# Optimization experiments

Hardware: AMD Instinct MI355X
Metric: run time of the kernel (lower is better)

Reference implementation:

```python
"""Hybrid macaron residual block with two parallel token mixers merged by per-channel sigmoid gates.

Per layer (pre-RMSNorm everywhere, plain residual adds):
  x <- x + 1/2 * SwiGLU_1(RMSNorm(x))
  h  = RMSNorm(x); one combined input projection h @ w_in whose columns are split into
       [conv GLU input | q | k | v (3 dilation head groups) | conv gate | attention gate]
       branch A: Conformer convolution module (GLU -> causal depthwise conv w=31 -> LayerNorm -> swish -> pointwise)
       branch B: causal LongNet-style dilated sliding-window attention with ALiBi,
                 head groups (window, dilation) = (128,1), (512,4), (2048,16); group outputs for the
                 same head slot merged by their softmax denominators, then projected to D_MODEL
  x <- x + W_o( sigmoid(g_A) * A + sigmoid(g_B) * B )
  x <- x + 1/2 * SwiGLU_2(RMSNorm(x))
final RMSNorm.
Input x: (BATCH, SEQ, D_MODEL) float32. Output: (BATCH, SEQ, D_MODEL).
"""
import jax, jax.numpy as jnp
from jax import lax
import numpy as np

D_MODEL = 1024
BATCH = 8
SEQ = 4096
DEPTH = 1

CONV_CH = D_MODEL
CONV_WIDTH = 31
HEAD_DIM = 128
HEADS_PER_GROUP = 4
ATTN_GROUPS = ((128, 1), (512, 4), (2048, 16))
N_GROUPS = len(ATTN_GROUPS)
N_ATTN_HEADS = HEADS_PER_GROUP * N_GROUPS
ATTN_WIDTH = N_ATTN_HEADS * HEAD_DIM
ATTN_OUT_WIDTH = HEADS_PER_GROUP * HEAD_DIM
BLOCK = 128
D_FF = 2816
EPS = 1e-6
IN_WIDTH = 2 * CONV_CH + 3 * ATTN_WIDTH + 2 * D_MODEL


def _alibi_slopes():
    h = np.arange(1, N_ATTN_HEADS + 1, dtype=np.float32)
    return np.power(np.float32(2.0), -8.0 * h / np.float32(N_ATTN_HEADS)).astype(np.float32)


def rmsnorm(x, g):
    xf = x.astype(jnp.float32)
    y = xf * lax.rsqrt(jnp.mean(xf * xf, axis=-1, keepdims=True) + EPS)
    return (y * g.astype(jnp.float32)).astype(x.dtype)


def swiglu_ffn(h, w_gate, w_up, w_down):
    return (jax.nn.silu(h @ w_gate) * (h @ w_up)) @ w_down


def conformer_conv(u, dw_kernel, dw_bias, ln_gain, ln_bias, w_out):
    a, b = jnp.split(u, 2, axis=-1)
    z = a * jax.nn.sigmoid(b)
    z = lax.conv_general_dilated(
        z, dw_kernel[:, None, :], window_strides=(1,),
        padding=[(CONV_WIDTH - 1, 0)],
        dimension_numbers=('NWC', 'WIO', 'NWC'),
        feature_group_count=CONV_CH) + dw_bias
    zf = z.astype(jnp.float32)
    mu = jnp.mean(zf, axis=-1, keepdims=True)
    var = jnp.mean(jnp.square(zf - mu), axis=-1, keepdims=True)
    zf = (zf - mu) * lax.rsqrt(var + EPS) * ln_gain.astype(jnp.float32) + ln_bias.astype(jnp.float32)
    z = jax.nn.silu(zf).astype(u.dtype)
    return z @ w_out


def dilated_group_attention(q, k, v, slopes, window, dilation):
    """Causal dilated sliding window: query t attends to t - dilation*j, j = 0..window/dilation.
    q, k, v: (B, S, H, E); slopes: (H,). Returns normalised output (B, S, H, E) and
    log softmax denominator (B, S, H) in float32."""
    B, S, H, E = q.shape
    span = window // dilation
    chunk = dilation * BLOCK
    s_pad = -(-S // chunk) * chunk
    L = s_pad // dilation
    nb = L // BLOCK

    def to_blocks(t):
        t = jnp.pad(t, ((0, 0), (0, s_pad - S), (0, 0), (0, 0)))
        t = t.reshape(B, L, dilation, H, E)
        t = t.transpose(0, 3, 2, 1, 4)
        return t.reshape(B, H, dilation, nb, BLOCK, E)

    def with_prev(t):
        prev = jnp.pad(t[:, :, :, :-1], ((0, 0), (0, 0), (0, 0), (1, 0), (0, 0), (0, 0)))
        return jnp.concatenate([prev, t], axis=4)

    qb = to_blocks(q)
    kc = with_prev(to_blocks(k))
    vc = with_prev(to_blocks(v))

    scores = jnp.einsum('bhrnqe,bhrnke->bhrnqk', qb, kc).astype(jnp.float32) * (E ** -0.5)
    qi = jnp.arange(BLOCK)[:, None]
    ki = jnp.arange(2 * BLOCK)[None, :]
    steps = BLOCK + qi - ki
    in_band = (steps >= 0) & (steps <= span)
    first_block = (jnp.arange(nb) == 0)[:, None, None]
    valid = in_band[None] & ~(first_block & (ki < BLOCK)[None])
    bias = -slopes[:, None, None] * (dilation * steps).astype(jnp.float32)
    scores = scores + bias[None, :, None, None]
    scores = jnp.where(valid[None, None, None], scores, -jnp.inf)
    m = jnp.max(scores, axis=-1, keepdims=True)
    p = jnp.exp(scores - m)
    denom = jnp.sum(p, axis=-1, keepdims=True)
    out = jnp.einsum('bhrnqk,bhrnke->bhrnqe', p.astype(vc.dtype), vc).astype(jnp.float32) / denom
    lse = (m + jnp.log(denom))[..., 0]

    out = out.astype(q.dtype).reshape(B, H, dilation, L, E).transpose(0, 3, 2, 1, 4)
    out = out.reshape(B, s_pad, H, E)[:, :S]
    lse = lse.reshape(B, H, dilation, L).transpose(0, 3, 2, 1).reshape(B, s_pad, H)[:, :S]
    return out, lse


def setup_inputs(seed: int = 0) -> dict:
    key = jax.random.key(seed)
    ks = jax.random.split(key, 24)

    def w(k, shape, fan_in):
        return jax.random.normal(k, shape, jnp.float32) * (fan_in ** -0.5)

    def gain(k, shape):
        return 1.0 + 0.02 * jax.random.normal(k, shape, jnp.float32)

    def small(k, shape):
        return 0.02 * jax.random.normal(k, shape, jnp.float32)

    Lr = DEPTH
    return {
        "x": jax.random.normal(ks[0], (BATCH, SEQ, D_MODEL), jnp.float32),
        "ffn1_norm": gain(ks[1], (Lr, D_MODEL)),
        "ffn1_w_gate": w(ks[2], (Lr, D_MODEL, D_FF), D_MODEL),
        "ffn1_w_up": w(ks[3], (Lr, D_MODEL, D_FF), D_MODEL),
        "ffn1_w_down": w(ks[4], (Lr, D_FF, D_MODEL), D_FF),
        "mix_norm": gain(ks[5], (Lr, D_MODEL)),
        "w_in": w(ks[6], (Lr, D_MODEL, IN_WIDTH), D_MODEL),
        "conv_dw_kernel": w(ks[7], (Lr, CONV_WIDTH, CONV_CH), CONV_WIDTH),
        "conv_dw_bias": small(ks[8], (Lr, CONV_CH)),
        "conv_ln_gain": gain(ks[9], (Lr, CONV_CH)),
        "conv_ln_bias": small(ks[10], (Lr, CONV_CH)),
        "conv_w_out": w(ks[11], (Lr, CONV_CH, D_MODEL), CONV_CH),
        "attn_w_out": w(ks[12], (Lr, ATTN_OUT_WIDTH, D_MODEL), ATTN_OUT_WIDTH),
        "w_o": w(ks[13], (Lr, D_MODEL, D_MODEL), D_MODEL),
        "ffn2_norm": gain(ks[14], (Lr, D_MODEL)),
        "ffn2_w_gate": w(ks[15], (Lr, D_MODEL, D_FF), D_MODEL),
        "ffn2_w_up": w(ks[16], (Lr, D_MODEL, D_FF), D_MODEL),
        "ffn2_w_down": w(ks[17], (Lr, D_FF, D_MODEL), D_FF),
        "final_norm": gain(ks[18], (D_MODEL,)),
    }


def reference(x, ffn1_norm, ffn1_w_gate, ffn1_w_up, ffn1_w_down, mix_norm, w_in,
              conv_dw_kernel, conv_dw_bias, conv_ln_gain, conv_ln_bias, conv_w_out,
              attn_w_out, w_o, ffn2_norm, ffn2_w_gate, ffn2_w_up, ffn2_w_down, final_norm):
    B, S, _ = x.shape
    slopes = jnp.asarray(_alibi_slopes())
    split_at = [2 * CONV_CH,
                2 * CONV_CH + ATTN_WIDTH,
                2 * CONV_CH + 2 * ATTN_WIDTH,
                2 * CONV_CH + 3 * ATTN_WIDTH,
                2 * CONV_CH + 3 * ATTN_WIDTH + D_MODEL]
    for l in range(DEPTH):
        x = x + 0.5 * swiglu_ffn(rmsnorm(x, ffn1_norm[l]), ffn1_w_gate[l], ffn1_w_up[l], ffn1_w_down[l])

        h = rmsnorm(x, mix_norm[l])
        proj = h @ w_in[l]
        u_conv, q, k, v, g_conv, g_attn = jnp.split(proj, split_at, axis=-1)

        y_conv = conformer_conv(u_conv, conv_dw_kernel[l], conv_dw_bias[l],
                                conv_ln_gain[l], conv_ln_bias[l], conv_w_out[l])

        q = q.reshape(B, S, N_GROUPS, HEADS_PER_GROUP, HEAD_DIM)
        k = k.reshape(B, S, N_GROUPS, HEADS_PER_GROUP, HEAD_DIM)
        v = v.reshape(B, S, N_GROUPS, HEADS_PER_GROUP, HEAD_DIM)
        outs, lses = [], []
        for gi, (window, dilation) in enumerate(ATTN_GROUPS):
            o_g, lse_g = dilated_group_attention(
                q[:, :, gi], k[:, :, gi], v[:, :, gi],
                slopes[gi * HEADS_PER_GROUP:(gi + 1) * HEADS_PER_GROUP], window, dilation)
            outs.append(o_g)
            lses.append(lse_g)
        outs = jnp.stack(outs, axis=0)
        lam = jax.nn.softmax(jnp.stack(lses, axis=0), axis=0)
        attn = jnp.sum(lam[..., None].astype(outs.dtype) * outs, axis=0)
        y_attn = attn.reshape(B, S, ATTN_OUT_WIDTH) @ attn_w_out[l]

        mixed = jax.nn.sigmoid(g_conv) * y_conv + jax.nn.sigmoid(g_attn) * y_attn
        x = x + mixed @ w_o[l]

        x = x + 0.5 * swiglu_ffn(rmsnorm(x, ffn2_norm[l]), ffn2_w_gate[l], ffn2_w_up[l], ffn2_w_down[l])
    return rmsnorm(x, final_norm)
```

## Files before the change

kernel.hip:

```cpp
#include <hip/hip_runtime.h>
#include <cstdio>
#include <cstdint>
namespace pg8 {
#define PG8_LAS __attribute__((address_space(3)))
typedef unsigned short bf16_t;
typedef short bf16x8 __attribute__((ext_vector_type(8)));
typedef float f32x4 __attribute__((ext_vector_type(4)));
typedef unsigned u32x4 __attribute__((ext_vector_type(4)));
constexpr int BM = 256, BK = 64, HALF = 128, HTB = HALF * BK * 2  , STAGE_BYTES = 8 * HTB, NXCD = 8, WGM = 8;

__host__ __device__ __forceinline__ int lds_byte(int r, int c) { const int st = (r >> 4) * 2 + (c >> 5), rr = r & 15, cc = c & 31, ob = rr * 64 + cc * 2; return st * 1024 + (ob ^ (((ob >> 9) & 1) << 5)); }
__host__ __device__ __forceinline__ void stage_rc(int b, int& R, int& C) { const int st = b / 1024, sb = b % 1024, swz = sb ^ (((sb >> 9) & 1) << 5); R = (st >> 1) * 16 + swz / 64; C = (st & 1) * 32 + (swz % 64) / 2; }
__host__ __device__ __forceinline__ int perm32(int rho) { const int n = rho >> 4, i = rho & 15; return 8 * (i >> 2) + 4 * n + (i & 3); }

struct Unit { int pm, pn; };
struct Gemm { const bf16_t* A; const bf16_t* Bt; int M, N, K; };

struct StaticOrder {
    int nM, nN, nwg, G, c;
    __host__ __device__ void init(int M, int N, int G_, int c_) { nM = M / BM; nN = N / BM; nwg = nM * nN; G = G_; c = c_; }
    __host__ __device__ bool next(int i, Unit& u) const {
        const long L = (long)i * G + c; if (L >= nwg) return false;
        int wgid = (int)L; { const int q = nwg / NXCD, r = nwg % NXCD, xcd = wgid % NXCD, off = wgid / NXCD; wgid = (xcd < r ? xcd * (q + 1) : r * (q + 1) + (xcd - r) * q) + off; }
        const int nig = WGM * nN, gid = wgid / nig, fm = gid * WGM, gsz = (nM - fm) < WGM ? (nM - fm) : WGM;
// ... 169 lines not shown
            if constexpr (SP2) {
            PG8_LDB(B0, 0, 0); PG8_LDB(B1, 0, 1); PG8_SCHED; PG8_LDA(At, 0, 0); PG8_STAGE(PG8_SA(1, 1), a1 + hstep, voffA);
            PG8_WAIT_V(8); PG8_WAIT_L(0); PG8_BAR; PG8_MMA(0, 0, At, B0); PG8_MMA(0, 1, At, B1); PG8_BAR; PG8_SCHED;
            PG8_LDA(At, 0, 1); PG8_STAGE(PG8_SB(0, 0), b2, voffB); PG8_STAGE(PG8_SB(0, 1), b2 + hstep, voffB); PG8_STAGE(PG8_SA(0, 0), a2, voffA);
            PG8_WAIT_V(8); PG8_WAIT_L(0); PG8_BAR; PG8_MMA(1, 0, At, B0); PG8_MMA(1, 1, At, B1); PG8_BAR; PG8_SCHED;
            PG8_LDB(B0, 1, 0); PG8_LDB(B1, 1, 1); PG8_SCHED; PG8_LDA(At, 1, 0); PG8_STAGE(PG8_SA(0, 1), a2 + hstep, voffA);
            PG8_WAIT_V(8); PG8_WAIT_L(0); PG8_BAR; PG8_MMA(0, 0, At, B0); PG8_MMA(0, 1, At, B1); PG8_BAR; PG8_SCHED;
            PG8_LDA(At, 1, 1); PG8_STAGE(PG8_SB(1, 0), b3, voffB); PG8_STAGE(PG8_SB(1, 1), b3 + hstep, voffB); PG8_STAGE(PG8_SA(1, 0), a3, voffA);
            PG8_WAIT_V(8); PG8_WAIT_L(0); PG8_BAR; PG8_MMA(1, 0, At, B0); PG8_MMA(1, 1, At, B1); PG8_BAR; PG8_SCHED;
            } else {
            PG8_LDB(B0, 0, 0); PG8_SCHED; PG8_LDA(At, 0, 0); PG8_STAGE(PG8_SA(1, 1), a1 + hstep, voffA);
            PG8_WAIT_L(8); PG8_BAR; PG8_WAIT_L(0); PG8_MMA(0, 0, At, B0); PG8_BAR; PG8_SCHED;
            PG8_LDB(B1, 0, 1); PG8_STAGE(PG8_SB(0, 0), b2, voffB);
            PG8_BAR; PG8_WAIT_L(0); PG8_MMA(0, 1, At, B1); PG8_BAR;
            PG8_LDA(At, 0, 1); PG8_STAGE(PG8_SA(0, 0), a2, voffA);
            PG8_BAR; PG8_WAIT_L(0); PG8_MMA(1, 0, At, B0); PG8_BAR; PG8_SCHED;
            PG8_STAGE(PG8_SB(0, 1), b2 + hstep, voffB);
            PG8_WAIT_V(6); PG8_BAR; PG8_MMA(1, 1, At, B1); PG8_BAR;
            PG8_LDB(B0, 1, 0); PG8_SCHED; PG8_LDA(At, 1, 0); PG8_STAGE(PG8_SA(0, 1), a2 + hstep, voffA);
            PG8_WAIT_L(8); PG8_BAR; PG8_WAIT_L(0); PG8_MMA(0, 0, At, B0); PG8_BAR; PG8_SCHED;
            PG8_LDB(B1, 1, 1); PG8_STAGE(PG8_SB(1, 0), b3, voffB);
            PG8_BAR; PG8_WAIT_L(0); PG8_MMA(0, 1, At, B1); PG8_BAR;
            PG8_LDA(At, 1, 1); PG8_STAGE(PG8_SA(1, 0), a3, voffA);
            PG8_BAR; PG8_WAIT_L(0); PG8_MMA(1, 0, At, B0); PG8_BAR; PG8_SCHED;
            PG8_STAGE(PG8_SB(1, 1), b3 + hstep, voffB);
            PG8_WAIT_V(6); PG8_BAR; PG8_MMA(1, 1, At, B1); PG8_BAR;
            }
        }
        if constexpr (ALIGN_EPI) { if (wr == 0) PG8_BAR; }
        if constexpr (!Epi::AFTER_DRAIN) { E(acc, cur, wr, wc, fr, fq); S.done(cur); }
        if (!has_next) break;
#pragma unroll
        for (int a = 0; a < 2; ++a)
#pragma unroll
            for (int b = 0; b < 2; ++b)
#pragma unroll
                for (int m = 0; m < 4; ++m)
#pragma unroll
                    for (int n = 0; n < 2; ++n) acc[a][b][m][n] = (f32x4){0.f, 0.f, 0.f, 0.f};
        cur = nxt; cA = nA; cB = nB; ++ui;
        if constexpr (ALIGN_EPI) { if (wr == 1) PG8_BAR; }
    }
    PG8_WAIT_V(0);
    if constexpr (!ALIGN_EPI) { if (wr == 0) PG8_BAR; }
    PG8_BAR;
    if constexpr (Epi::AFTER_DRAIN) { E.fused(acc, cur, wr, wc, fr, fq, lds, wid, lane); S.done(cur); }
#undef PG8_SA
#undef PG8_SB
#undef PG8_STAGE
#undef PG8_LDA
#undef PG8_LDB
#undef PG8_MMA
#undef PG8_WAIT_V
#undef PG8_WAIT_L
#undef PG8_BAR
#undef PG8_SCHED
}
}

#include <hip/hip_cooperative_groups.h>
namespace cg = cooperative_groups;
using pg8::sigmoid_f; using pg8::bf_lo; using pg8::bf_hi;
#define LAS __attribute__((address_space(3)))
typedef unsigned short bf16;
typedef unsigned v4u __attribute__((ext_vector_type(4)));
typedef unsigned v2u __attribute__((ext_vector_type(2)));
typedef float f32x4 __attribute__((ext_vector_type(4)));
typedef float f32x2 __attribute__((ext_vector_type(2)));
typedef short bf16x8 __attribute__((ext_vector_type(8)));
typedef short v4i16_t __attribute__((ext_vector_type(4)));

constexpr int NWAVES = 8, NTHREADS = 512;
constexpr int SEQ = 4096, BATCH = 8, M = BATCH * SEQ, D = 1024, FF = 2816, NIN = 8704, AW = 1536, CW = 31;
constexpr float EPS = 1e-6f;
constexpr size_t MiB = 1u << 20;
constexpr size_t WS_CTL = 0;
constexpr size_t WS_WGU1 = 1 * MiB, WS_WD1 = 12 * MiB, WS_WGU2 = 18 * MiB, WS_WD2 = 29 * MiB, WS_WIN = 35 * MiB, WS_WC = 52 * MiB, WS_WA = 54 * MiB, WS_WO = 55 * MiB;
constexpr size_t WS_H = 58 * MiB;
constexpr size_t WS_ZC = 122 * MiB;
constexpr size_t WS_Q = 186 * MiB;
constexpr size_t WS_K = 282 * MiB;
constexpr size_t WS_V = 378 * MiB;
constexpr size_t WS_LSE = 474 * MiB;
constexpr size_t WS_ATT = 476 * MiB;
constexpr size_t WS_ZG = WS_K;
constexpr size_t WS_G = WS_K;
constexpr size_t WS_T1 = WS_K + 128 * MiB;
constexpr size_t WS_MIX = WS_H;
constexpr size_t WS_A1 = WS_Q;
constexpr size_t WS_END = 508 * MiB;
static_assert(WS_T1 + 64 * MiB <= WS_LSE && WS_A1 + (size_t)M * FF * 2 <= WS_LSE, "ws map");

constexpr int LDS_BYTES = 147456;

__device__ __forceinline__ float wave_sum(float v) {
#pragma unroll
    for (int o = 1; o < 64; o <<= 1) v += __shfl_xor(v, o);
    return v;
}
__device__ __forceinline__ unsigned pk2(float lo, float hi) { return pg8::cvt_pk_bf16(lo, hi); }

__device__ __forceinline__ int dst_row(int map, int n) {
    if (map == 3) { if (n < 1024) map = 1; else if (n < 2048) { map = 2; n -= 1024; } else map = 0; }
    if (map == 0) return n;
    return 256 * (n >> 7) + (n & 127) + (map == 2 ? 128 : 0);
}
__device__ __forceinline__ void transpose_item(const float* W, int K, int N, bf16* WT, int map, LAS float* scr, int item, int lane) {
    const int nblk = N / 32, kb = item / nblk, nb = item % nblk, k0 = 64 * kb, n0 = 32 * nb;
    float wv[32];
#pragma unroll
    for (int i = 0; i < 32; ++i) wv[i] = W[(size_t)(k0 + 2 * i + (lane >> 5)) * N + n0 + (lane & 31)];
#pragma unroll
    for (int i = 0; i < 32; ++i) scr[(2 * i + (lane >> 5)) * 33 + (lane & 31)] = wv[i];
    asm volatile("s_waitcnt lgkmcnt(0)" ::: "memory");
    const int c = lane & 7; const int r0 = dst_row(map, n0);
#pragma unroll
    for (int j = 0; j < 4; ++j) { const int n = (lane >> 3) + 8 * j; const LAS float* s = scr + (8 * c) * 33 + n;
        v4u o; o.x = pk2(s[0 * 33], s[1 * 33]); o.y = pk2(s[2 * 33], s[3 * 33]); o.z = pk2(s[4 * 33], s[5 * 33]); o.w = pk2(s[6 * 33], s[7 * 33]);
        *(v4u*)(WT + (size_t)(r0 + n) * K + k0 + 8 * c) = o; }
    asm volatile("s_waitcnt lgkmcnt(0)" ::: "memory");
}

template <bool OUT_BF16> __device__ __forceinline__ void rms_rows(const float* X, const float* gain, void* out, int gw, int NGW, int lane) {
    f32x4 gv[4];
#pragma unroll
    for (int j = 0; j < 4; ++j) gv[j] = ((const f32x4*)gain)[lane + 64 * j];
    for (int m0 = gw * 4; m0 < M; m0 += NGW * 4) {
        f32x4 v[4][4]; float s[4];
#pragma unroll
        for (int r = 0; r < 4; ++r) { const f32x4* xr = (const f32x4*)(X + (size_t)(m0 + r) * D) + lane;
#pragma unroll
            for (int j = 0; j < 4; ++j) v[r][j] = xr[64 * j]; }
#pragma unroll
        for (int r = 0; r < 4; ++r) { float a = 0.f;
#pragma unroll
            for (int j = 0; j < 4; ++j) a += (v[r][j].x * v[r][j].x + v[r][j].y * v[r][j].y) + (v[r][j].z * v[r][j].z + v[r][j].w * v[r][j].w);
            s[r] = a; }
#pragma unroll
        for (int o = 1; o < 64; o <<= 1) {
#pragma unroll
            for (int r = 0; r < 4; ++r) s[r] += __shfl_xor(s[r], o); }
#pragma unroll
        for (int r = 0; r < 4; ++r) { const float rstd = 1.0f / sqrtf(s[r] * (1.0f / D) + EPS);
            if (OUT_BF16) { v2u* o8 = (v2u*)((bf16*)out + (size_t)(m0 + r) * D) + lane;
#pragma unroll
                for (int j = 0; j < 4; ++j) { v2u w; w.x = pk2(v[r][j].x * rstd * gv[j].x, v[r][j].y * rstd * gv[j].y); w.y = pk2(v[r][j].z * rstd * gv[j].z, v[r][j].w * rstd * gv[j].w); o8[64 * j] = w; }
            } else { f32x4* o = (f32x4*)((float*)out + (size_t)(m0 + r) * D) + lane;
#pragma unroll
                for (int j = 0; j < 4; ++j) o[64 * j] = v[r][j] * rstd * gv[j]; } }
    }
}

constexpr int CT = 16;
__device__ __forceinline__ void conv_phase(const bf16* Zg, const float* dwk, const float* dwb, const float* lng, const float* lnb, bf16* ZC, LAS float* red, int blk, int G) {
    const int tid = threadIdx.x, lane = tid & 63, wave = tid >> 6, c = 2 * tid;
    float w0[CW], w1[CW];
#pragma unroll
    for (int j = 0; j < CW; ++j) { const f32x2 t = *(const f32x2*)(dwk + j * D + c); w0[j] = t.x; w1[j] = t.y; }
    const f32x2 bb = *(const f32x2*)(dwb + c), gg = *(const f32x2*)(lng + c), lb = *(const f32x2*)(lnb + c);
    for (int tile = blk; tile < M / CT; tile += G) {
        const int t0 = tile * CT, s0 = t0 & (SEQ - 1);
        float z0[CT + CW - 1], z1[CT + CW - 1];
#pragma unroll
        for (int i = 0; i < CT + CW - 1; ++i) { const bool valid = (s0 + i - (CW - 1)) >= 0; unsigned pk = 0u;
            if (valid) pk = *(const unsigned*)(Zg + (size_t)(t0 + i - (CW - 1)) * D + c);
            z0[i] = bf_lo(pk); z1[i] = bf_hi(pk); }
        float o0[CT], o1[CT];
#pragma unroll
        for (int t = 0; t < CT; ++t) { float a0 = bb.x, a1 = bb.y;
#pragma unroll
            for (int j = 0; j < CW; ++j) { a0 += w0[j] * z0[t + j]; a1 += w1[j] * z1[t + j]; }
            o0[t] = a0; o1[t] = a1; }
#pragma unroll
        for (int t = 0; t < CT; ++t) { const float s1 = wave_sum(o0[t] + o1[t]), s2 = wave_sum(o0[t] * o0[t] + o1[t] * o1[t]);
            if (lane == 0) { red[(2 * t) * 8 + wave] = s1; red[(2 * t + 1) * 8 + wave] = s2; } }
        __syncthreads();
        unsigned* outp = (unsigned*)(ZC + (size_t)t0 * D + c);
#pragma unroll
        for (int t = 0; t < CT; ++t) {
            const f32x4 a = *(const LAS f32x4*)(red + (2 * t) * 8), b = *(const LAS f32x4*)(red + (2 * t) * 8 + 4);
            const f32x4 p = *(const LAS f32x4*)(red + (2 * t + 1) * 8), q = *(const LAS f32x4*)(red + (2 * t + 1) * 8 + 4);
            const float s1 = ((a.x + a.y) + (a.z + a.w)) + ((b.x + b.y) + (b.z + b.w)), s2 = ((p.x + p.y) + (p.z + p.w)) + ((q.x + q.y) + (q.z + q.w));
            const float mu = s1 * (1.0f / D); const float var = fmaxf(s2 * (1.0f / D) - mu * mu, 0.f); const float rstd = 1.0f / sqrtf(var + EPS);
            float y0 = (o0[t] - mu) * rstd * gg.x + lb.x, y1 = (o1[t] - mu) * rstd * gg.y + lb.y;
            y0 = y0 * sigmoid_f(y0); y1 = y1 * sigmoid_f(y1);
            outp[(size_t)t * (D / 2)] = pk2(y0, y1); }
        __syncthreads();
    }
}

constexpr int VROW = 272;
constexpr int ATT_UNITS = BATCH * 12 * 32;
__device__ __forceinline__ v4i16_t tr16(const LAS unsigned char* p) { return __builtin_amdgcn_ds_read_tr16_b64_v4i16((LAS v4i16_t*)p); }
struct AttnPre { v4u k[4], v[4]; bf16x8 q[4]; };
struct AttnIdx { size_t row0; int hg, dsh, n; };
__device__ __forceinline__ AttnIdx attn_decode(int unit) {
    AttnIdx x; const int bh = unit >> 5, j = unit & 31; x.hg = bh % 12; const int gi = x.hg >> 2;
    x.dsh = 2 * gi; const int nbsh = 5 - x.dsh;
    x.n = j & ((1 << nbsh) - 1);
    x.row0 = (size_t)bh * SEQ + (size_t)j * 128; return x;
}
constexpr int ATT_HB = 128 * VROW;
constexpr int ATT_KOFF = 0, ATT_VOFF = 2 * ATT_HB;
__device__ __forceinline__ void attn_load_kv(AttnPre& p, const bf16* K, const bf16* V, size_t r0, int tid) {
#pragma unroll
    for (int i = 0; i < 4; ++i) { const size_t off = r0 * 128 + (size_t)(tid + 512 * i) * 8; p.k[i] = *(const v4u*)(K + off); p.v[i] = *(const v4u*)(V + off); }
}
__device__ __forceinline__ void attn_load(AttnPre& p, const bf16* Q, const bf16* K, const bf16* V, int unit, int tid, int w, int lq, int g) {
    const AttnIdx x = attn_decode(unit);
    attn_load_kv(p, K, V, x.row0, tid);
#pragma unroll
    for (int s = 0; s < 4; ++s) p.q[s] = *(const bf16x8*)(Q + (x.row0 + 16 * w + lq) * 128 + 32 * s + 8 * g);
}
__device__ __forceinline__ void attn_stage(LAS unsigned char* lds, const AttnPre& p, int half, int tid) {
#pragma unroll
    for (int i = 0; i < 4; ++i) { const int cidx = tid + 512 * i, row = cidx >> 4, ch = cidx & 15;
        *(LAS v4u*)(lds + ATT_KOFF + half * ATT_HB + row * VROW + ch * 16) = p.k[i]; *(LAS v4u*)(lds + ATT_VOFF + half * ATT_HB + row * VROW + ch * 16) = p.v[i]; }
}
__device__ __forceinline__ void attn_compute(LAS unsigned char* lds, const bf16x8 (&qf)[4], bf16* O, float* LSE, int unit, int f, int lane, int w, int lq, int g) {
    const AttnIdx x = attn_decode(unit); const int hg = x.hg, n = x.n;
    int rowT[9];
#pragma unroll
    for (int T = 0; T < 9; ++T) { const int kk0 = 16 * w + 16 * T; rowT[T] = ((((kk0 >> 7) ^ f) & 1) << 7) + (kk0 & 127); }
    f32x4 st[9];
    const LAS unsigned char* kb = lds + ATT_KOFF + lq * VROW + 16 * g;
#pragma unroll
    for (int T = 0; T < 9; ++T) { f32x4 a = (f32x4){0.f, 0.f, 0.f, 0.f}; const LAS unsigned char* kp = kb + rowT[T] * VROW;
#pragma unroll
        for (int s = 0; s < 4; ++s) { const bf16x8 kf = *(const LAS bf16x8*)(kp + 64 * s); a = __builtin_amdgcn_mfma_f32_16x16x32_bf16(kf, qf[s], a, 0, 0, 0); }
        st[T] = a; }
    const float slope2 = __builtin_amdgcn_exp2f(-(float)(8 * (hg + 1)) * (1.0f / 12.0f)) * (float)(1 << x.dsh) * 1.4426950408889634f;
    float mx = -__builtin_inff();
#pragma unroll
    for (int T = 0; T < 9; ++T)
#pragma unroll
        for (int reg = 0; reg < 4; ++reg) { const int steps = 128 + lq - 16 * T - 4 * g - reg, ki = 16 * w + 16 * T + 4 * g + reg;
            const bool valid = (steps >= 0) && (steps <= 128) && (n > 0 || ki >= 128);
            const float v = valid ? st[T][reg] - slope2 * (float)steps : -__builtin_inff(); st[T][reg] = v; mx = fmaxf(mx, v); }
    mx = fmaxf(mx, __shfl_xor(mx, 16)); mx = fmaxf(mx, __shfl_xor(mx, 32));
    float sum = 0.f;
#pragma unroll
    for (int T = 0; T < 9; ++T)
#pragma unroll
        for (int reg = 0; reg < 4; ++reg) { const float p = __builtin_amdgcn_exp2f(st[T][reg] - mx); st[T][reg] = p; sum += p; }
    sum += __shfl_xor(sum, 16); sum += __shfl_xor(sum, 32);
    bf16x8 pf[5];
#pragma unroll
    for (int u = 0; u < 5; ++u) { v4u t; t.x = pk2(st[2 * u][0], st[2 * u][1]); t.y = pk2(st[2 * u][2], st[2 * u][3]);
        if (u < 4) { t.z = pk2(st[2 * u + 1][0], st[2 * u + 1][1]); t.w = pk2(st[2 * u + 1][2], st[2 * u + 1][3]); } else { t.z = 0u; t.w = 0u; }
        pf[u] = __builtin_bit_cast(bf16x8, t); }
    const LAS unsigned char* vb = lds + ATT_VOFF + (4 * g + ((lane & 15) >> 2)) * VROW + (lane & 3) * 16;
    f32x4 o[4][2];
#pragma unroll
    for (int cp = 0; cp < 4; ++cp) { o[cp][0] = (f32x4){0.f, 0.f, 0.f, 0.f}; o[cp][1] = (f32x4){0.f, 0.f, 0.f, 0.f}; }
#pragma unroll
    for (int u = 0; u < 5; ++u) { const LAS unsigned char* vlo = vb + rowT[2 * u] * VROW; const LAS unsigned char* vhi = vb + rowT[u < 4 ? 2 * u + 1 : 8] * VROW;
#pragma unroll
        for (int cp = 0; cp < 4; ++cp)
#pragma unroll
            for (int h2 = 0; h2 < 2; ++h2) {
                const v4i16_t lo = tr16(vlo + cp * 64 + h2 * 8), hi = tr16(vhi + cp * 64 + h2 * 8);
                const bf16x8 vf = (bf16x8){lo[0], lo[1], lo[2], lo[3], hi[0], hi[1], hi[2], hi[3]};
                o[cp][h2] = __builtin_amdgcn_mfma_f32_16x16x32_bf16(vf, pf[u], o[cp][h2], 0, 0, 0); } }
    const float inv = 1.0f / sum;
    const size_t rq = x.row0 + 16 * w + lq;
    bf16* op = O + rq * 128 + 8 * g;
#pragma unroll
    for (int cp = 0; cp < 4; ++cp) { const f32x4 a = o[cp][0] * inv, c = o[cp][1] * inv;
        v4u t; t.x = pk2(a[0], a[1]); t.y = pk2(a[2], a[3]); t.z = pk2(c[0], c[1]); t.w = pk2(c[2], c[3]);
        *(v4u*)(op + 32 * cp) = t; }
    if (g == 0) LSE[rq] = mx + __builtin_amdgcn_logf(sum);
}
__device__ __forceinline__ void attn_phase(LAS unsigned char* lds, const bf16* Q, const bf16* K, const bf16* V, bf16* O, float* LSE, int vcu, int G) {
    const int tid = threadIdx.x, lane = tid & 63, w = __builtin_amdgcn_readfirstlane(tid >> 6), lq = lane & 15, g = lane >> 4;
    const int upb = (ATT_UNITS + G - 1) / G; const int u0 = vcu * upb; int u1 = u0 + upb; if (u1 > ATT_UNITS) u1 = ATT_UNITS;
    if (u0 >= u1) return;
    for (int i = tid; i < 4 * ATT_HB / 16; i += NTHREADS) ((LAS v4u*)lds)[i] = (v4u){0u, 0u, 0u, 0u};
    __syncthreads();
    AttnPre pre; int f = 0;
    { const AttnIdx x0 = attn_decode(u0); if (x0.n > 0) { attn_load_kv(pre, K, V, x0.row0 - 128, tid); attn_stage(lds, pre, f, tid); } }
    attn_load(pre, Q, K, V, u0, tid, w, lq, g);
    for (int u = u0; u < u1; ++u) {
        bf16x8 qf[4];
#pragma unroll
        for (int s = 0; s < 4; ++s) qf[s] = pre.q[s];
        attn_stage(lds, pre, f ^ 1, tid);
        __syncthreads();
        if (u + 1 < u1) attn_load(pre, Q, K, V, u + 1, tid, w, lq, g);
        attn_compute(lds, qf, O, LSE, u, f, lane, w, lq, g);
        __syncthreads();
        f ^= 1;
    }
}

__device__ __forceinline__ void merge_rows(const bf16* OG, const float* LSE, bf16* ATT, int gw, int NGW, int lane) {
    const int hh = lane >> 4, c0 = (lane & 15) * 8;
    for (int m0 = gw * 4; m0 < M; m0 += NGW * 4) {
        float l[4][3]; v4u a[4][3];
#pragma unroll
        for (int r = 0; r < 4; ++r) { const int m = m0 + r, b = m >> 12, s = m & 4095;
#pragma unroll
            for (int gi = 0; gi < 3; ++gi) { const int dsh = 2 * gi; const int pos = ((s & ((1 << dsh) - 1)) << (12 - dsh)) + (s >> dsh);
                const size_t row = (size_t)(b * 12 + gi * 4 + hh) * 4096 + pos; l[r][gi] = LSE[row]; a[r][gi] = *(const v4u*)(OG + row * 128 + c0); } }
#pragma unroll
        for (int r = 0; r < 4; ++r) {
            const float mx = fmaxf(l[r][0], fmaxf(l[r][1], l[r][2]));
            float e0 = __builtin_amdgcn_exp2f(l[r][0] - mx), e1 = __builtin_amdgcn_exp2f(l[r][1] - mx), e2 = __builtin_amdgcn_exp2f(l[r][2] - mx);
            const float inv = 1.0f / (e0 + e1 + e2); e0 *= inv; e1 *= inv; e2 *= inv;
            const v4u A = a[r][0], B = a[r][1], C = a[r][2]; v4u o;
            o.x = pk2(e0 * bf_lo(A.x) + e1 * bf_lo(B.x) + e2 * bf_lo(C.x), e0 * bf_hi(A.x) + e1 * bf_hi(B.x) + e2 * bf_hi(C.x));
            o.y = pk2(e0 * bf_lo(A.y) + e1 * bf_lo(B.y) + e2 * bf_lo(C.y), e0 * bf_hi(A.y) + e1 * bf_hi(B.y) + e2 * bf_hi(C.y));
            o.z = pk2(e0 * bf_lo(A.z) + e1 * bf_lo(B.z) + e2 * bf_lo(C.z), e0 * bf_hi(A.z) + e1 * bf_hi(B.z) + e2 * bf_hi(C.z));
            o.w = pk2(e0 * bf_lo(A.w) + e1 * bf_lo(B.w) + e2 * bf_lo(C.w), e0 * bf_hi(A.w) + e1 * bf_hi(B.w) + e2 * bf_hi(C.w));
            *(v4u*)(ATT + (size_t)(m0 + r) * 512 + hh * 128 + c0) = o; }
    }
}

#define XB_TMO      128
#define XB_XCNT(j)  (256  + 64 * (j))
#define XB_XSUB(j)  (1280 + 64 * (j))
#define XB_XGEN(j)  (2304 + 64 * (j))
#define XB_TOP      3328
#define XB_TOPGEN   3392
#define XCD_BAR_WORDS 3456
#define XB_SPIN_CAP (1u << 18)

__device__ __forceinline__ unsigned xb_ld(unsigned* p)              { return __hip_atomic_load(p, __ATOMIC_RELAXED, __HIP_MEMORY_SCOPE_AGENT); }
__device__ __forceinline__ unsigned xb_add(unsigned* p, unsigned v) { return __hip_atomic_fetch_add(p, v, __ATOMIC_RELAXED, __HIP_MEMORY_SCOPE_AGENT); }
__device__ __forceinline__ unsigned xb_xcc_id() { return (unsigned)__builtin_amdgcn_s_getreg((3 << 11) | 20) & 0xFu; }
#define XB_SPIN(cond, bar) do { unsigned _sp = 0; while (cond) { __builtin_amdgcn_s_sleep(1); \
    if ((++_sp & 255u) == 0u) { if (xb_ld(&(bar)[XB_TMO])) break; if (_sp > XB_SPIN_CAP) { atomicAdd(&(bar)[XB_TMO], 1u); break; } } } } while (0)

struct XcdBarrier {
    unsigned* bar; unsigned x;
    volatile LAS unsigned* st;
};

__device__ __forceinline__ XcdBarrier xcd_barrier_post(unsigned* bar, volatile LAS unsigned* st) {
    XcdBarrier b; b.bar = bar; b.x = xb_xcc_id(); b.st = st;
    if (threadIdx.x == 0) (void)xb_add(&bar[XB_XCNT(b.x)], 1u);
    return b;
}
__device__ __forceinline__ void xcd_barrier_complete(unsigned* bar, unsigned x, unsigned& nloc, unsigned& nx) {
    const unsigned G = gridDim.x * gridDim.y * gridDim.z;
    unsigned sum, cnt, mine, sp = 0u;
    for (;;) {
        sum = 0u; cnt = 0u; mine = 0u;
#pragma unroll
        for (unsigned j = 0; j < 16; ++j) { const unsigned c = xb_ld(&bar[XB_XCNT(j)]); sum += c; cnt += (c > 0u) ? 1u : 0u; mine = (j == x) ? c : mine; }
        if (sum == G) break;
        __builtin_amdgcn_s_sleep(1);
        if ((++sp & 255u) == 0u) { if (xb_ld(&bar[XB_TMO])) break; if (sp > XB_SPIN_CAP) { atomicAdd(&bar[XB_TMO], 1u); break; } }
    }
    nloc = mine > 0u ? mine : 1u; nx = cnt > 0u ? cnt : 1u;
}

__device__ __forceinline__ void xcd_barrier(const XcdBarrier& b) {
    asm volatile("s_waitcnt vmcnt(0)" ::: "memory");
    __syncthreads();
    if (threadIdx.x == 0) {
        unsigned* bar = b.bar;
        __builtin_amdgcn_s_waitcnt(0);
        unsigned nloc = b.st[0], nx = b.st[1];
        if (nloc == 0u) { xcd_barrier_complete(bar, b.x, nloc, nx); b.st[0] = nloc; b.st[1] = nx; }
        const unsigned old = xb_add(&bar[XB_XSUB(b.x)], 1u);
        const unsigned gen = old / nloc;
        if (old + 1u == (gen + 1u) * nloc) {
            __builtin_amdgcn_fence(__ATOMIC_RELEASE, "agent");
            asm volatile("s_waitcnt vmcnt(0)" ::: "memory");
            const unsigned og = xb_add(&bar[XB_TOP], 1u);
            const unsigned tg = og / nx;
            if (og + 1u == (tg + 1u) * nx) xb_add(&bar[XB_TOPGEN], 1u);
            else XB_SPIN(xb_ld(&bar[XB_TOPGEN]) == tg, bar);
            __builtin_amdgcn_fence(__ATOMIC_ACQUIRE, "agent");
            xb_add(&bar[XB_XGEN(b.x)], 1u);
            asm volatile("s_waitcnt vmcnt(0)" ::: "memory");
        } else {
            XB_SPIN(xb_ld(&bar[XB_XGEN(b.x)]) == gen, bar);
            __builtin_amdgcn_fence(__ATOMIC_ACQUIRE, "agent");
            asm volatile("s_waitcnt vmcnt(0)" ::: "memory");
        }
    }
    __syncthreads();
}

struct Args { const float* in[19]; float* out; unsigned char* ws; int ph_lo, ph_hi; };
#ifndef MK_MULTI
#define MK_MULTI 0
#endif
#if MK_MULTI
#define GRID_SYNC() do { } while (0)
#else
#ifndef MK_CG
#define MK_CG 0
#endif
#if MK_CG
#define GRID_SYNC() do { __threadfence(); cg::this_grid().sync(); } while (0)
#else
#define GRID_SYNC() xcd_barrier(xbar)
#endif
#endif

__global__ void __launch_bounds__(NTHREADS, 2) fwd_kernel(Args args) {
    extern __shared__ __attribute__((aligned(16))) unsigned char lds_raw[];
    LAS unsigned char* lds = (LAS unsigned char*)lds_raw;
    const int tid = threadIdx.x, lane = tid & 63, wave = __builtin_amdgcn_readfirstlane(tid >> 6);
    const int G = gridDim.x, bx = blockIdx.x; const int vcu = (G % 8 == 0) ? (bx % 8) * (G / 8) + bx / 8 : bx;
    const int gw = vcu * NWAVES + wave, NGW = G * NWAVES;
    unsigned char* ws = args.ws;
#if !MK_MULTI && !MK_CG
    volatile LAS unsigned* xst = (volatile LAS unsigned*)(lds + LDS_BYTES - 128);
    if (tid < 2) xst[tid] = 0u;
    __syncthreads();
    XcdBarrier xbar = xcd_barrier_post((unsigned*)(ws + WS_CTL), xst);
#endif
    const float* x = args.in[0];
    float* X = args.out;
    bf16* Wgu1 = (bf16*)(ws + WS_WGU1); bf16* Wd1 = (bf16*)(ws + WS_WD1); bf16* Wgu2 = (bf16*)(ws + WS_WGU2); bf16* Wd2 = (bf16*)(ws + WS_WD2);
    bf16* Win = (bf16*)(ws + WS_WIN); bf16* Wc = (bf16*)(ws + WS_WC); bf16* Wa = (bf16*)(ws + WS_WA); bf16* Wo = (bf16*)(ws + WS_WO);
    bf16* H = (bf16*)(ws + WS_H); bf16* ZC = (bf16*)(ws + WS_ZC); bf16* Qb = (bf16*)(ws + WS_Q); bf16* Kb = (bf16*)(ws + WS_K); bf16* Vb = (bf16*)(ws + WS_V);
    float* LSE = (float*)(ws + WS_LSE); bf16* ATT = (bf16*)(ws + WS_ATT); bf16* ZG = (bf16*)(ws + WS_ZG); bf16* GT = (bf16*)(ws + WS_G);
    bf16* T1 = (bf16*)(ws + WS_T1); bf16* MIX = (bf16*)(ws + WS_MIX); bf16* A1 = (bf16*)(ws + WS_A1);
    const int lo = args.ph_lo, hi = args.ph_hi;
#define IN(k) (lo <= (k) && (k) < hi)
#define SEAM(k) do { if (IN(k) && IN((k) + 1)) GRID_SYNC(); } while (0)
#define GEMM_PHASE(EPI, Aptr, Bptr, Nn, Kk, ...) do { pg8::Gemm g_{Aptr, Bptr, M, Nn, Kk}; pg8::StaticOrder S_; S_.init(M, Nn, G, bx); EPI E_{__VA_ARGS__}; \
        pg8::gemm_phase<EPI, pg8::StaticOrder, true, true>(lds, g_, S_, E_); } while (0)

    if (IN(0)) {
        LAS float* scr = (LAS float*)(lds + wave * 16384);
        constexpr int I_GU = 16 * 88, I_DN = 44 * 32, I_IN = 16 * 272, I_C = 16 * 32, I_A = 8 * 32;
        constexpr int NITEMS = 6 * I_GU + I_IN + 2 * I_C + I_A;
        static_assert(I_DN == I_GU, "items");
        for (int it = gw; it < NITEMS; it += NGW) {
            int r = it;
            if (r < I_GU) { transpose_item(args.in[2], D, FF, Wgu1, 1, scr, r, lane); continue; } r -= I_GU;
            if (r < I_GU) { transpose_item(args.in[3], D, FF, Wgu1, 2, scr, r, lane); continue; } r -= I_GU;
            if (r < I_GU) { transpose_item(args.in[4], FF, D, Wd1, 0, scr, r, lane); continue; } r -= I_GU;
            if (r < I_GU) { transpose_item(args.in[15], D, FF, Wgu2, 1, scr, r, lane); continue; } r -= I_GU;
            if (r < I_GU) { transpose_item(args.in[16], D, FF, Wgu2, 2, scr, r, lane); continue; } r -= I_GU;
            if (r < I_GU) { transpose_item(args.in[17], FF, D, Wd2, 0, scr, r, lane); continue; } r -= I_GU;
            if (r < I_IN) { transpose_item(args.in[6], D, NIN, Win, 3, scr, r, lane); continue; } r -= I_IN;
            if (r < I_C) { transpose_item(args.in[11], D, D, Wc, 0, scr, r, lane); continue; } r -= I_C;
            if (r < I_A) { transpose_item(args.in[12], 512, D, Wa, 0, scr, r, lane); continue; } r -= I_A;
            transpose_item(args.in[13], D, D, Wo, 0, scr, r, lane);
        }
        rms_rows<true>(x, args.in[1], H, gw, NGW, lane);
        __syncthreads();
    }
    SEAM(0);
    if (IN(1)) GEMM_PHASE(pg8::EpiPair<0>, H, Wgu1, 2 * FF, D, A1, FF);
    SEAM(1);
    if (IN(2)) GEMM_PHASE(pg8::EpiResid, A1, Wd1, D, FF, x, X, D, 0.5f);
    SEAM(2);
    if (IN(3)) rms_rows<true>(X, args.in[5], H, gw, NGW, lane);
    SEAM(3);
    if (IN(4)) GEMM_PHASE(pg8::EpiPair<1>, H, Win, 2048, D, ZG, D);
    SEAM(4);
    if (IN(5)) conv_phase(ZG, args.in[7], args.in[8], args.in[9], args.in[10], ZC, (LAS float*)lds, bx, G);
    SEAM(5);
    if (IN(6)) GEMM_PHASE(pg8::EpiQKV, H, Win + (size_t)2048 * D, 3 * AW, D, Qb, (size_t)(WS_K - WS_Q) / 2, 0.08838834764831845f * 1.4426950408889634f);
    SEAM(6);
    if (IN(7)) attn_phase(lds, Qb, Kb, Vb, Qb, LSE, vcu, G);
    SEAM(7);
    if (IN(8)) { merge_rows(Qb, LSE, ATT, gw, NGW, lane); __syncthreads(); }
    if (IN(8)) GEMM_PHASE(pg8::EpiSig, H, Win + (size_t)6656 * D, 2048, D, GT, 2048);
    SEAM(8);
    if (IN(9)) GEMM_PHASE(pg8::EpiGate<false>, ZC, Wc, D, D, nullptr, GT, 2048, T1);
    SEAM(9);
    if (IN(10)) GEMM_PHASE(pg8::EpiGate<true>, ATT, Wa, D, 512, T1, GT + 1024, 2048, MIX);
    SEAM(10);
    if (IN(11)) GEMM_PHASE(pg8::EpiResid, MIX, Wo, D, D, X, X, D, 1.0f);
    SEAM(11);
    if (IN(12)) rms_rows<true>(X, args.in[14], H, gw, NGW, lane);
    SEAM(12);
    if (IN(13)) GEMM_PHASE(pg8::EpiPair<0>, H, Wgu2, 2 * FF, D, A1, FF);
    SEAM(13);
    if (IN(14)) GEMM_PHASE(pg8::EpiResid, A1, Wd2, D, FF, X, X, D, 0.5f);
    SEAM(14);
    if (IN(15)) rms_rows<false>(X, args.in[18], X, gw, NGW, lane);
#undef IN
#undef SEAM
}
constexpr int NPHASES = 16;

extern "C" void kernel_launch(void* const* d_in, const int* in_sizes, int n_in, void* d_out, int out_size, void* d_ws, size_t ws_size, hipStream_t stream) {
    static int grid = 0;
    if (grid == 0) {
        if (n_in != 19 || out_size != M * D || ws_size < WS_END) { fprintf(stderr, "kernel_launch: unexpected shapes (n_in %d out %d ws %zu)\n", n_in, out_size, ws_size); grid = -1; return; }
        int dev = 0, cus = 0, per_cu = 0;
        hipGetDevice(&dev); hipDeviceGetAttribute(&cus, hipDeviceAttributeMultiprocessorCount, dev);
        if (hipFuncSetAttribute((const void*)fwd_kernel, hipFuncAttributeMaxDynamicSharedMemorySize, LDS_BYTES) != hipSuccess) { fprintf(stderr, "kernel_launch: hipFuncSetAttribute failed\n"); grid = -1; return; }
        if (hipOccupancyMaxActiveBlocksPerMultiprocessor(&per_cu, (const void*)fwd_kernel, NTHREADS, LDS_BYTES) != hipSuccess || per_cu < 1) { fprintf(stderr, "kernel_launch: occupancy query says %d\n", per_cu); per_cu = 1; }
        (void)hipGetLastError();
        if (per_cu > 1) per_cu = 1;
        grid = cus * per_cu;
    }
    if (grid < 0) return;
    Args a{};
    for (int i = 0; i < 19; ++i) a.in[i] = (const float*)d_in[i];
    a.out = (float*)d_out; a.ws = (unsigned char*)d_ws;
#if MK_MULTI
    for (int p = 0; p < NPHASES; ++p) { a.ph_lo = p; a.ph_hi = p + 1; hipLaunchKernelGGL(fwd_kernel, dim3(grid), dim3(NTHREADS), LDS_BYTES, stream, a); }
#else
    a.ph_lo = 0; a.ph_hi = NPHASES;
#if MK_CG
    void* kargs[] = {&a};
    hipError_t e = hipLaunchCooperativeKernel((const void*)fwd_kernel, dim3(grid), dim3(NTHREADS), kargs, LDS_BYTES, stream);
    if (e != hipSuccess) fprintf(stderr, "cooperative launch failed: %s (grid %d)\n", hipGetErrorString(e), grid);
#else
    if (hipMemsetAsync((char*)d_ws + WS_CTL, 0, 65536, stream) != hipSuccess) { fprintf(stderr, "kernel_launch: memset failed\n"); return; }
    hipLaunchKernelGGL(fwd_kernel, dim3(grid), dim3(NTHREADS), LDS_BYTES, stream, a);
#endif
#endif
}
```

Baseline: 2.114 ms.

## Give each block a contiguous tile range in conv phase with sliding halo reuse

The depthwise conv phase now assigns each block a contiguous range of time tiles instead of a strided set. The 30-row halo is carried in registers from one tile to the next, and the next tile's rows are prefetched while the current one is computed. The 32 per-row LayerNorm sums are reduced together with a butterfly shuffle-transpose instead of 32 separate wave reductions, and a few threads compute mu/rstd once into LDS. This cuts redundant global loads and shuffle traffic, at the cost of higher register pressure and possible load imbalance when the tile count does not divide evenly by the block count.

```diff
diff --git a/kernel.hip b/kernel.hip
--- a/kernel.hip
+++ b/kernel.hip
@@ -345,39 +345,68 @@
 }
 
 constexpr int CT = 16;
-__device__ __forceinline__ void conv_phase(const bf16* Zg, const float* dwk, const float* dwb, const float* lng, const float* lnb, bf16* ZC, LAS float* red, int blk, int G) {
+__device__ __forceinline__ void conv_phase(const bf16* Zg, const float* dwk, const float* dwb, const float* lng, const float* lnb, bf16* ZC, LAS float* red, int vcu, int G) {
     const int tid = threadIdx.x, lane = tid & 63, wave = tid >> 6, c = 2 * tid;
     float w0[CW], w1[CW];
 #pragma unroll
     for (int j = 0; j < CW; ++j) { const f32x2 t = *(const f32x2*)(dwk + j * D + c); w0[j] = t.x; w1[j] = t.y; }
     const f32x2 bb = *(const f32x2*)(dwb + c), gg = *(const f32x2*)(lng + c), lb = *(const f32x2*)(lnb + c);
-    for (int tile = blk; tile < M / CT; tile += G) {
-        const int t0 = tile * CT, s0 = t0 & (SEQ - 1);
-        float z0[CT + CW - 1], z1[CT + CW - 1];
+    constexpr int NT = M / CT; const int tpb = (NT + G - 1) / G; const int tb = vcu * tpb; int te = tb + tpb; if (te > NT) te = NT;
+    if (tb >= te) return;
+    float z0[CT + CW - 1], z1[CT + CW - 1]; unsigned nx[CT];
+    { const int t0 = tb * CT, s0 = t0 & (SEQ - 1);
 #pragma unroll
         for (int i = 0; i < CT + CW - 1; ++i) { const bool valid = (s0 + i - (CW - 1)) >= 0; unsigned pk = 0u;
             if (valid) pk = *(const unsigned*)(Zg + (size_t)(t0 + i - (CW - 1)) * D + c);
-            z0[i] = bf_lo(pk); z1[i] = bf_hi(pk); }
+            z0[i] = bf_lo(pk); z1[i] = bf_hi(pk); } }
+    for (int tile = tb; tile < te; ++tile) {
+        const int t0 = tile * CT; const bool more = (tile + 1 < te);
+        if (more) {
+#pragma unroll
+            for (int i = 0; i < CT; ++i) nx[i] = *(const unsigned*)(Zg + (size_t)(t0 + CT + i) * D + c); }
         float o0[CT], o1[CT];
 #pragma unroll
-        for (int t = 0; t < CT; ++t) { float a0 = bb.x, a1 = bb.y;
-#pragma unroll
-            for (int j = 0; j < CW; ++j) { a0 += w0[j] * z0[t + j]; a1 += w1[j] * z1[t + j]; }
-            o0[t] = a0; o1[t] = a1; }
-#pragma unroll
-        for (int t = 0; t < CT; ++t) { const float s1 = wave_sum(o0[t] + o1[t]), s2 = wave_sum(o0[t] * o0[t] + o1[t] * o1[t]);
-            if (lane == 0) { red[(2 * t) * 8 + wave] = s1; red[(2 * t + 1) * 8 + wave] = s2; } }
+        for (int t = 0; t < CT; ++t) { o0[t] = bb.x; o1[t] = bb.y; }
+#pragma unroll
+        for (int j = 0; j < CW; ++j) {
+#pragma unroll
+            for (int t = 0; t < CT; ++t) { o0[t] += w0[j] * z0[t + j]; o1[t] += w1[j] * z1[t + j]; } }
+        { const bool fresh = (((t0 + CT) & (SEQ - 1)) == 0);
+#pragma unroll
+            for (int i = 0; i < CW - 1; ++i) { z0[i] = fresh ? 0.f : z0[i + CT]; z1[i] = fresh ? 0.f : z1[i + CT]; } }
+        { float k32[2 * CT];
+#pragma unroll
+            for (int t = 0; t < CT; ++t) { k32[2 * t] = o0[t] + o1[t]; k32[2 * t + 1] = o0[t] * o0[t] + o1[t] * o1[t]; }
+            float k16[16], k8[8], k4[4], k2[2];
+            const bool b5 = (lane & 32) != 0, b4 = (lane & 16) != 0, b3 = (lane & 8) != 0, b2 = (lane & 4) != 0, b1 = (lane & 2) != 0;
+#pragma unroll
+            for (int k = 0; k < 16; ++k) { const float send = b5 ? k32[k] : k32[16 + k], mine = b5 ? k32[16 + k] : k32[k]; k16[k] = mine + __shfl_xor(send, 32); }
+#pragma unroll
+            for (int k = 0; k < 8; ++k) { const float send = b4 ? k16[k] : k16[8 + k], mine = b4 ? k16[8 + k] : k16[k]; k8[k] = mine + __shfl_xor(send, 16); }
+#pragma unroll
+            for (int k = 0; k < 4; ++k) { const float send = b3 ? k8[k] : k8[4 + k], mine = b3 ? k8[4 + k] : k8[k]; k4[k] = mine + __shfl_xor(send, 8); }
+#pragma unroll
+            for (int k = 0; k < 2; ++k) { const float send = b2 ? k4[k] : k4[2 + k], mine = b2 ? k4[2 + k] : k4[k]; k2[k] = mine + __shfl_xor(send, 4); }
+            const float send1 = b1 ? k2[0] : k2[1], mine1 = b1 ? k2[1] : k2[0]; float tot = mine1 + __shfl_xor(send1, 2);
+            tot += __shfl_xor(tot, 1);
+            if ((lane & 1) == 0) red[(lane >> 1) * 8 + wave] = tot; }
+        __syncthreads();
+        if (tid < CT) {
+            const f32x4 a = *(const LAS f32x4*)(red + (2 * tid) * 8), b = *(const LAS f32x4*)(red + (2 * tid) * 8 + 4);
+            const f32x4 p = *(const LAS f32x4*)(red + (2 * tid + 1) * 8), q = *(const LAS f32x4*)(red + (2 * tid + 1) * 8 + 4);
+            const float s1 = ((a.x + a.y) + (a.z + a.w)) + ((b.x + b.y) + (b.z + b.w)), s2 = ((p.x + p.y) + (p.z + p.w)) + ((q.x + q.y) + (q.z + q.w));
+            const float mu = s1 * (1.0f / D); const float var = fmaxf(s2 * (1.0f / D) - mu * mu, 0.f);
+            *(LAS f32x2*)(red + 256 + 2 * tid) = (f32x2){mu, 1.0f / sqrtf(var + EPS)}; }
         __syncthreads();
         unsigned* outp = (unsigned*)(ZC + (size_t)t0 * D + c);
 #pragma unroll
-        for (int t = 0; t < CT; ++t) {
-            const f32x4 a = *(const LAS f32x4*)(red + (2 * t) * 8), b = *(const LAS f32x4*)(red + (2 * t) * 8 + 4);
-            const f32x4 p = *(const LAS f32x4*)(red + (2 * t + 1) * 8), q = *(const LAS f32x4*)(red + (2 * t + 1) * 8 + 4);
-            const float s1 = ((a.x + a.y) + (a.z + a.w)) + ((b.x + b.y) + (b.z + b.w)), s2 = ((p.x + p.y) + (p.z + p.w)) + ((q.x + q.y) + (q.z + q.w));
-            const float mu = s1 * (1.0f / D); const float var = fmaxf(s2 * (1.0f / D) - mu * mu, 0.f); const float rstd = 1.0f / sqrtf(var + EPS);
-            float y0 = (o0[t] - mu) * rstd * gg.x + lb.x, y1 = (o1[t] - mu) * rstd * gg.y + lb.y;
+        for (int t = 0; t < CT; ++t) { const f32x2 st = *(const LAS f32x2*)(red + 256 + 2 * t);
+            float y0 = (o0[t] - st.x) * st.y * gg.x + lb.x, y1 = (o1[t] - st.x) * st.y * gg.y + lb.y;
             y0 = y0 * sigmoid_f(y0); y1 = y1 * sigmoid_f(y1);
             outp[(size_t)t * (D / 2)] = pk2(y0, y1); }
+        if (more) {
+#pragma unroll
+            for (int i = 0; i < CT; ++i) { z0[CW - 1 + i] = bf_lo(nx[i]); z1[CW - 1 + i] = bf_hi(nx[i]); } }
         __syncthreads();
     }
 }
@@ -650,7 +679,7 @@
     SEAM(3);
     if (IN(4)) GEMM_PHASE(pg8::EpiPair<1>, H, Win, 2048, D, ZG, D);
     SEAM(4);
-    if (IN(5)) conv_phase(ZG, args.in[7], args.in[8], args.in[9], args.in[10], ZC, (LAS float*)lds, bx, G);
+    if (IN(5)) conv_phase(ZG, args.in[7], args.in[8], args.in[9], args.in[10], ZC, (LAS float*)lds, vcu, G);
     SEAM(5);
     if (IN(6)) GEMM_PHASE(pg8::EpiQKV, H, Win + (size_t)2048 * D, 3 * AW, D, Qb, (size_t)(WS_K - WS_Q) / 2, 0.08838834764831845f * 1.4426950408889634f);
     SEAM(6);
```

After: 2.051 ms. -3.0%, faster.
